# Kernel optimization log

Hardware: AMD Instinct MI355X
Metric: run time of the kernel (lower is better)

Reference implementation:

```python
import math
import jax, jax.numpy as jnp
from jax import lax
import numpy as np

D_MODEL = 2048
BATCH = 16
SEQ = 256
DEPTH = 2
DEC_BATCH = 2
DEC_SEQ = 4096
PAST_LEN = 512

GRID_W = 64
GDN_HEADS = 4
GDN_DK = 128
GDN_DV = 128
GDN_W = GDN_HEADS * GDN_DV
CONV_K = 4
CHUNK = 64
DIFF_HEADS = 8
DIFF_DQK = 64
DIFF_DV = 2 * DIFF_DQK
DIFF_QK_W = DIFF_HEADS * 2 * DIFF_DQK
DIFF_W = DIFF_HEADS * DIFF_DV
Q_BLOCK = 128
ROPE_BASE = 10000.0
POOL_WINDOWS = (2, 4, 8, 16)
POOL_GROUPS = len(POOL_WINDOWS)
POOL_GW = 128
POOL_W = POOL_GROUPS * POOL_GW
MIX_W = GDN_W + DIFF_W + POOL_W
D_FF = 5632
N_MOD = 9
EPS = 1e-6
IN_SPLIT_SIZES = (3 * GDN_W, GDN_W, 2 * GDN_HEADS, 2 * GDN_HEADS, DIFF_QK_W, DIFF_QK_W, DIFF_W, POOL_W)
IN_COLS = sum(IN_SPLIT_SIZES)
IN_SPLITS = tuple(int(s) for s in np.cumsum(IN_SPLIT_SIZES)[:-1])


def lambda_init(l):
    return 0.8 - 0.6 * math.exp(-0.3 * l)


def rmsnorm(x, g):
    xf = x.astype(jnp.float32)
    y = xf * lax.rsqrt(jnp.mean(xf * xf, axis=-1, keepdims=True) + EPS)
    return (y * g.astype(jnp.float32)).astype(x.dtype)


def l2norm(x):
    xf = x.astype(jnp.float32)
    return (xf * lax.rsqrt(jnp.sum(xf * xf, axis=-1, keepdims=True) + EPS)).astype(x.dtype)


def modulate(x, shift, scale):
    return x * (1.0 + scale) + shift


def swiglu(h, w_in, w_out):
    gate, up = jnp.split(h @ w_in, 2, axis=-1)
    return (jax.nn.silu(gate) * up) @ w_out


def short_conv(x, w):
    L = x.shape[1]
    left = CONV_K // 2
    xp = jnp.pad(x, ((0, 0), (left, CONV_K - 1 - left), (0, 0)))
    return sum(xp[:, j:j + L] * w[j] for j in range(CONV_K))


def axial_rope(x):
    L = x.shape[1]
    rows = L // GRID_W
    row = jnp.broadcast_to(jnp.arange(rows)[:, None], (rows, GRID_W)).reshape(L).astype(jnp.float32)
    col = jnp.broadcast_to(jnp.arange(GRID_W)[None, :], (rows, GRID_W)).reshape(L).astype(jnp.float32)
    half = DIFF_DQK // 2
    inv_freq = ROPE_BASE ** (-jnp.arange(0, half, 2, dtype=jnp.float32) / half)

    def rot(xa, pos):
        ang = pos[:, None] * inv_freq[None, :]
        cos = jnp.cos(ang)[None, :, None, None, :]
        sin = jnp.sin(ang)[None, :, None, None, :]
        x1, x2 = jnp.split(xa.astype(jnp.float32), 2, axis=-1)
        return jnp.concatenate([x1 * cos - x2 * sin, x1 * sin + x2 * cos], axis=-1)

    out = jnp.concatenate([rot(x[..., :half], row), rot(x[..., half:], col)], axis=-1)
    return out.astype(x.dtype)


def gdn_chunked(q, k, v, g, beta, s0):
    B, L, H, _ = q.shape
    n = L // CHUNK
    f32 = jnp.float32

    def to_chunks(t):
        t = t.astype(f32).reshape((B, n, CHUNK, H) + t.shape[3:])
        return jnp.moveaxis(t, 3, 2)

    qc, kc, vc = to_chunks(q), to_chunks(k), to_chunks(v)
    gc = jnp.cumsum(to_chunks(g), axis=-1)
    bc = to_chunks(beta)
    kb = kc * bc[..., None]
    vb = vc * bc[..., None]
    tri = jnp.tril(jnp.ones((CHUNK, CHUNK), bool))
    strict = jnp.tril(jnp.ones((CHUNK, CHUNK), bool), k=-1)
    decay = jnp.exp(jnp.where(tri, gc[..., :, None] - gc[..., None, :], -jnp.inf))
    lmat = jnp.where(strict, jnp.einsum('bnhid,bnhjd->bnhij', kb, kc) * decay, 0.0)
    eye = jnp.eye(CHUNK, dtype=f32)
    tmat = lax.linalg.triangular_solve(eye + lmat, jnp.broadcast_to(eye, lmat.shape),
                                       left_side=True, lower=True, unit_diagonal=True)
    u = jnp.einsum('bnhij,bnhjv->bnhiv', tmat, vb)
    w = jnp.einsum('bnhij,bnhjk->bnhik', tmat, kb * jnp.exp(gc)[..., None])
    a_intra = jnp.einsum('bnhid,bnhjd->bnhij', qc, kc) * decay
    qg = qc * jnp.exp(gc)[..., None]
    kd = kc * jnp.exp(gc[..., -1:] - gc)[..., None]
    glast = jnp.exp(gc[..., -1])

    def step(S, xs):
        u_i, w_i, qg_i, a_i, kd_i, gl_i = xs
        v_new = u_i - jnp.einsum('bhck,bhkv->bhcv', w_i, S)
        o = jnp.einsum('bhck,bhkv->bhcv', qg_i, S) + jnp.einsum('bhij,bhjv->bhiv', a_i, v_new)
        S = S * gl_i[..., None, None] + jnp.einsum('bhck,bhcv->bhkv', kd_i, v_new)
        return S, o

    xs = tuple(jnp.moveaxis(t, 1, 0) for t in (u, w, qg, a_intra, kd, glast))
    s_fin, o = lax.scan(step, s0.astype(f32), xs)
    o = o.transpose(1, 0, 3, 2, 4).reshape(B, L, H, v.shape[-1])
    return o.astype(v.dtype), s_fin


def diff_attention(q, k, v, lam):
    B, Lq, H = q.shape[:3]
    nb = Lq // Q_BLOCK
    qb = jnp.moveaxis(q.reshape(B, nb, Q_BLOCK, H, 2, DIFF_DQK), 1, 0)
    scale = DIFF_DQK ** -0.5

    def block(qi):
        s = jnp.einsum('bqhmd,bkhmd->bmhqk', qi, k, preferred_element_type=jnp.float32) * scale
        p = jax.nn.softmax(s, axis=-1)
        pd = p[:, 0] - lam * p[:, 1]
        return jnp.einsum('bhqk,bkhv->bqhv', pd.astype(v.dtype), v)

    o = lax.map(block, qb)
    return jnp.moveaxis(o, 0, 1).reshape(B, Lq, H, v.shape[-1])


def centred_mean(x, w):
    B, L, C = x.shape
    a = w // 2
    b = w - a - 1
    cs = jnp.concatenate([jnp.zeros((B, 1, C), jnp.float32), jnp.cumsum(x.astype(jnp.float32), axis=1)], axis=1)
    t = jnp.arange(L)
    lo = jnp.clip(t - a, 0, L)
    hi = jnp.clip(t + b + 1, 0, L)
    cnt = (hi - lo).astype(jnp.float32)
    return ((cs[:, hi] - cs[:, lo]) / cnt[None, :, None]).astype(x.dtype)


def token_mixing(h, lp, l, ctx):
    B, L, _ = h.shape
    proj = h @ lp['w_in']
    qkv, z, a, b, dq, dk, dv, pin = jnp.split(proj, IN_SPLITS, axis=-1)

    qkv = jax.nn.silu(short_conv(qkv, lp['gdn_conv']))
    gq, gk, gv = jnp.split(qkv, 3, axis=-1)
    gq = l2norm(gq.reshape(B, L, GDN_HEADS, GDN_DK)) * (GDN_DK ** -0.5)
    gk = l2norm(gk.reshape(B, L, GDN_HEADS, GDN_DK))
    gv = gv.reshape(B, L, GDN_HEADS, GDN_DV)
    a = a.reshape(B, L, 2, GDN_HEADS).astype(jnp.float32)
    g = -jnp.exp(lp['gdn_a_log'].astype(jnp.float32)) * jax.nn.softplus(a + lp['gdn_dt_bias'].astype(jnp.float32))
    beta = jax.nn.sigmoid(b.reshape(B, L, 2, GDN_HEADS).astype(jnp.float32))
    if ctx is None:
        s0 = jnp.zeros((B, 2, GDN_HEADS, GDN_DK, GDN_DV), jnp.float32)
    else:
        s0 = ctx[2]
    flip = lambda t: jnp.flip(t, axis=1)
    o_f, s_f = gdn_chunked(gq, gk, gv, g[:, :, 0], beta[:, :, 0], s0[:, 0])
    o_b, s_b = gdn_chunked(flip(gq), flip(gk), flip(gv), flip(g[:, :, 1]), flip(beta[:, :, 1]), s0[:, 1])
    o_gdn = rmsnorm(o_f + flip(o_b), lp['gdn_norm']) * jax.nn.silu(z.reshape(B, L, GDN_HEADS, GDN_DV))

    dq = dq.reshape(B, L, DIFF_HEADS, 2, DIFF_DQK)
    dk = dk.reshape(B, L, DIFF_HEADS, 2, DIFF_DQK)
    dv = dv.reshape(B, L, DIFF_HEADS, DIFF_DV)
    if ctx is None:
        keys, vals, queries = dk, dv, dq
    else:
        ck = ctx[0].reshape(B, -1, DIFF_HEADS, 2, DIFF_DQK)
        keys = jnp.concatenate([ck, axial_rope(dk)], axis=1)
        vals = jnp.concatenate([ctx[1], dv], axis=1)
        queries = axial_rope(dq)
    lam_vec = lp['diff_lam'].astype(jnp.float32)
    lam_init = lambda_init(l)
    lam = jnp.exp(jnp.sum(lam_vec[0] * lam_vec[1])) - jnp.exp(jnp.sum(lam_vec[2] * lam_vec[3])) + lam_init
    o_diff = rmsnorm(diff_attention(queries, keys, vals, lam), lp['diff_norm']) * (1.0 - lam_init)

    pg = pin.reshape(B, L, POOL_GROUPS, POOL_GW)
    pooled = jnp.stack([centred_mean(pg[:, :, i], w) - pg[:, :, i] for i, w in enumerate(POOL_WINDOWS)], axis=2)
    o_pool = jnp.einsum('blgc,gcd->blgd', pooled, lp['pool_w']).reshape(B, L, POOL_W) * lp['pool_scale']

    cat = jnp.concatenate([o_gdn.reshape(B, L, GDN_W), o_diff.reshape(B, L, DIFF_W), o_pool], axis=-1)
    out = cat @ lp['w_out']
    if ctx is None:
        ctx_out = (dk.reshape(B, L, DIFF_HEADS, 2 * DIFF_DQK), dv, jnp.stack([s_f, s_b], axis=1).astype(h.dtype))
    else:
        ctx_out = None
    return out, ctx_out


def trunk_layer(x, cond, lp, l, ctx):
    ada = jax.nn.silu(cond) @ lp['w_ada'] + lp['b_ada']
    sh1, sc1, g1, shm, scm, gm, sh2, sc2, g2 = [t[:, None, :] for t in jnp.split(ada, N_MOD, axis=-1)]
    h = modulate(rmsnorm(x, lp['norm_ffn1']), sh1, sc1)
    x = x + 0.5 * g1 * swiglu(h, lp['ffn1_in'], lp['ffn1_out'])
    h = modulate(rmsnorm(x, lp['norm_mix']), shm, scm)
    mixed, ctx_out = token_mixing(h, lp, l, ctx)
    x = x + gm * mixed
    h = modulate(rmsnorm(x, lp['norm_ffn2']), sh2, sc2)
    x = x + 0.5 * g2 * swiglu(h, lp['ffn2_in'], lp['ffn2_out'])
    return x, ctx_out


def setup_inputs(seed: int = 0) -> dict:
    key = jax.random.key(seed)
    ks = jax.random.split(key, 32)
    f32 = jnp.float32
    nrm = lambda k, shape, s: jax.random.normal(k, shape, f32) * s
    gain = lambda k, shape: 1.0 + 0.02 * jax.random.normal(k, shape, f32)
    dt = jnp.exp(jax.random.uniform(ks[15], (DEPTH, 2, GDN_HEADS), f32, math.log(1e-3), math.log(1e-1)))
    return {
        'x_prompt': nrm(ks[0], (BATCH, SEQ, D_MODEL), 1.0),
        'x_sample': nrm(ks[1], (DEC_BATCH, DEC_SEQ, D_MODEL), 1.0),
        'c': nrm(ks[2], (DEC_BATCH, D_MODEL), 1.0),
        'cache_k': nrm(ks[3], (DEC_BATCH, DEPTH, PAST_LEN, DIFF_HEADS, 2 * DIFF_DQK), 1.0),
        'cache_v': nrm(ks[4], (DEC_BATCH, DEPTH, PAST_LEN, DIFF_HEADS, DIFF_DV), 1.0),
        'state_gdn': nrm(ks[5], (DEC_BATCH, DEPTH, 2, GDN_HEADS, GDN_DK, GDN_DV), 0.3),
        'c_ctx': nrm(ks[6], (D_MODEL,), 1.0),
        'w_ada': nrm(ks[7], (DEPTH, D_MODEL, N_MOD * D_MODEL), 0.3 * D_MODEL ** -0.5),
        'b_ada': nrm(ks[8], (DEPTH, N_MOD * D_MODEL), 0.02),
        'norm_ffn1': gain(ks[9], (DEPTH, D_MODEL)),
        'ffn1_in': nrm(ks[10], (DEPTH, D_MODEL, 2 * D_FF), D_MODEL ** -0.5),
        'ffn1_out': nrm(ks[11], (DEPTH, D_FF, D_MODEL), D_FF ** -0.5),
        'norm_mix': gain(ks[12], (DEPTH, D_MODEL)),
        'w_in': nrm(ks[13], (DEPTH, D_MODEL, IN_COLS), D_MODEL ** -0.5),
        'gdn_conv': nrm(ks[14], (DEPTH, CONV_K, 3 * GDN_W), CONV_K ** -0.5),
        'gdn_a_log': jnp.log(jax.random.uniform(ks[16], (DEPTH, 2, GDN_HEADS), f32, 1.0, 16.0)),
        'gdn_dt_bias': dt + jnp.log(-jnp.expm1(-dt)),
        'gdn_norm': gain(ks[17], (DEPTH, GDN_DV)),
        'diff_lam': nrm(ks[18], (DEPTH, 4, DIFF_DQK), 0.1),
        'diff_norm': gain(ks[19], (DEPTH, DIFF_DV)),
        'pool_w': nrm(ks[20], (DEPTH, POOL_GROUPS, POOL_GW, POOL_GW), POOL_GW ** -0.5),
# ... rest of the reference not shown
```

## Files before the change

### kernel.hip

```cpp
#include <hip/hip_runtime.h>
#include <cstdio>
#include <cstdint>
namespace pg8 {
#define PG8_LAS __attribute__((address_space(3)))
typedef unsigned short bf16_t;
typedef short bf16x8 __attribute__((ext_vector_type(8)));
typedef float f32x4 __attribute__((ext_vector_type(4)));
typedef unsigned u32x4 __attribute__((ext_vector_type(4)));
constexpr int BM = 256, BK = 64, HALF = 128, HTB = HALF * BK * 2  , STAGE_BYTES = 8 * HTB, NXCD = 8, WGM = 8;

__host__ __device__ __forceinline__ int lds_byte(int r, int c) { const int st = (r >> 4) * 2 + (c >> 5), rr = r & 15, cc = c & 31, ob = rr * 64 + cc * 2; return st * 1024 + (ob ^ (((ob >> 9) & 1) << 5)); }
__host__ __device__ __forceinline__ void stage_rc(int b, int& R, int& C) { const int st = b / 1024, sb = b % 1024, swz = sb ^ (((sb >> 9) & 1) << 5); R = (st >> 1) * 16 + swz / 64; C = (st & 1) * 32 + (swz % 64) / 2; }
__host__ __device__ __forceinline__ int perm32(int rho) { const int n = rho >> 4, i = rho & 15; return 8 * (i >> 2) + 4 * n + (i & 3); }

struct Unit { int pm, pn, half; };
struct Gemm { const bf16_t* A; const bf16_t* Bt; int M, N, K, pad; };

struct StaticOrder {
    int nM, nN, nwg, G, c, nfull, halves;
    __host__ __device__ __forceinline__ void init(int M, int N, int G_, int c_, int bm = BM) { nM = M / bm; nN = N / BM; nwg = nM * nN; G = G_; c = c_; nfull = (nwg / G) * G; const int rem = nwg - nfull; halves = (bm == BM && rem > 0 && 2 * rem <= G) ? 1 : 0; }
    __host__ __device__ __forceinline__ bool next(int i, Unit& u) const {
        long L = (long)i * G + c; u.half = 0;
        if (halves && L >= nfull) { if (L >= nfull + G) return false; L = nfull + (c >> 1); u.half = 1 + (c & 1); }
        if (L >= nwg) return false;
// ... 35 lines not shown
        f32x4 gv[2][2];
#pragma unroll
        for (int bj = 0; bj < 2; ++bj)
#pragma unroll
            for (int n = 0; n < 2; ++n) gv[bj][n] = *(const f32x4*)(gp + bj * HALF + n * 16) * coef;
#pragma unroll
        for (int ai = 0; ai < 2; ++ai) { if (ai == 1 && u.half) break;
#pragma unroll
            for (int m = 0; m < 4; ++m) { float* rowp = X + (size_t)(row0 + ai * HALF + m * 16) * ldc + col0;
#pragma unroll
                for (int bj = 0; bj < 2; ++bj)
#pragma unroll
                    for (int n = 0; n < 2; ++n) { f32x4* p = (f32x4*)(rowp + bj * HALF + n * 16); *p = *p + gv[bj][n] * acc[ai][bj][m][n]; } } }
    }
};
struct EpiResidTQ {
    static constexpr bool PERM = false, AFTER_DRAIN = false;
    float* X; const float* R0; const float* R1; const float* gate; int ldc, cond_stride; float coef; int pad;
    __device__ __forceinline__ void operator()(const f32x4 (&acc)[2][2][4][2], const Unit& u, int wr, int wc, int fr, int fq) const {
        const int rbase = u.pm * 192, col0 = u.pn * BM + wc * 32 + 4 * fq;
        constexpr int AI[6] = {0, 0, 0, 0, 1, 1}, MM[6] = {0, 1, 2, 3, 0, 1};
        int cur_cond; f32x4 gv[2][2];
        { const int rg0 = rbase + wr * 64; cur_cond = rg0 < 4096 ? 0 : (rg0 < 8192 ? 1 : 2); const float* gp = gate + (size_t)cur_cond * cond_stride + col0;
#pragma unroll
          for (int bj = 0; bj < 2; ++bj)
#pragma unroll
              for (int n = 0; n < 2; ++n) gv[bj][n] = *(const f32x4*)(gp + bj * HALF + n * 16) * coef; }
#pragma unroll
        for (int hb = 0; hb < 2; ++hb) {
            f32x4 xin[3][2][2];
#pragma unroll
            for (int q = 0; q < 3; ++q) { const int g = 3 * hb + q, rg = rbase + (AI[g] ? HALF + wr * 32 : wr * 64) + MM[g] * 16; const float* rowp = (rg < 4096 ? R0 + (size_t)(rg + fr) * ldc : R1 + (size_t)(rg + fr - 4096) * ldc) + col0;
#pragma unroll
                for (int bj = 0; bj < 2; ++bj)
#pragma unroll
                    for (int n = 0; n < 2; ++n) xin[q][bj][n] = *(const f32x4*)(rowp + bj * HALF + n * 16); }
#pragma unroll
            for (int q = 0; q < 3; ++q) { const int g = 3 * hb + q, rg = rbase + (AI[g] ? HALF + wr * 32 : wr * 64) + MM[g] * 16, cond = rg < 4096 ? 0 : (rg < 8192 ? 1 : 2);
                if (cond != cur_cond) { cur_cond = cond; const float* gp = gate + (size_t)cond * cond_stride + col0;
#pragma unroll
                    for (int bj = 0; bj < 2; ++bj)
#pragma unroll
                        for (int n = 0; n < 2; ++n) gv[bj][n] = *(const f32x4*)(gp + bj * HALF + n * 16) * coef; }
                float* rowp = X + (size_t)(rg + fr) * ldc + col0;
#pragma unroll
                for (int bj = 0; bj < 2; ++bj)
#pragma unroll
                    for (int n = 0; n < 2; ++n) *(f32x4*)(rowp + bj * HALF + n * 16) = xin[q][bj][n] + gv[bj][n] * acc[AI[g]][bj][MM[g]][n]; }
        }
    }
};
struct EpiProj {
    static constexpr bool PERM = true, AFTER_DRAIN = false;
    bf16_t* P; float* AB; float* CK; float* CV;
    __device__ __forceinline__ void operator()(const f32x4 (&acc)[2][2][4][2], const Unit& u, int wr, int wc, int fr, int fq) const {
        const int row0 = u.pm * BM + wr * 64 + fr + (u.half == 2 ? HALF : 0), col0 = u.pn * BM + wc * 32 + 8 * fq;
        if (u.pn < 22) {
            const bool cache = u.pm < 16 && u.pn >= 12 && u.pn < 20;
            float* cp = (u.pn < 16 ? CK : CV) + ((size_t)(u.pm * 2) * 256 + (row0 & 255)) * 1024 + (u.pn & 3) * 256 + wc * 32 + 8 * fq;
            bf16_t* rowp = P + (size_t)row0 * 5632 + col0;
#pragma unroll
            for (int ai = 0; ai < 2; ++ai) { if (ai == 1 && u.half) break;
#pragma unroll
                for (int m = 0; m < 4; ++m) {
#pragma unroll
                    for (int bj = 0; bj < 2; ++bj) { const f32x4 v0 = acc[ai][bj][m][0], v1 = acc[ai][bj][m][1];
                        u32x4 w; w.x = cvt_pk_bf16(v0[0], v0[1]); w.y = cvt_pk_bf16(v0[2], v0[3]); w.z = cvt_pk_bf16(v1[0], v1[1]); w.w = cvt_pk_bf16(v1[2], v1[3]);
                        *(u32x4*)(rowp + bj * HALF) = w;
                        if (cache) { *(f32x4*)(cp + bj * HALF) = v0; *(f32x4*)(cp + bj * HALF + 4) = v1; } }
                    rowp += (m == 3 ? (HALF - 48) : 16) * 5632; cp += (m == 3 ? (HALF - 48) : 16) * 1024; asm volatile("" : "+v"(rowp), "+v"(cp)); } }
        } else {
            if (wc == 0 && fq < 2) {
#pragma unroll
                for (int ai = 0; ai < 2; ++ai) { if (ai == 1 && u.half) break;
#pragma unroll
                    for (int m = 0; m < 4; ++m) { float* rowp = AB + (size_t)(row0 + ai * HALF + m * 16) * 16 + 8 * fq;
                        *(f32x4*)rowp = acc[ai][0][m][0]; *(f32x4*)(rowp + 4) = acc[ai][0][m][1]; } }
            }
        }
    }
};
template <class Epi, class Sched, bool ALIGN_EPI = false, bool SP2 = false, bool TQ = false>
__device__ __forceinline__ void gemm_phase(PG8_LAS unsigned char* lds, const Gemm g, const Sched& S, const Epi& E, const int tid) {
    const int wid = __builtin_amdgcn_readfirstlane(tid >> 6), lane = tid & 63, wr = wid >> 2, wc = wid & 3, fr = lane & 15, fq = lane >> 4;
    const int K = g.K, nt = K / BK;
    unsigned voffA[2], voffB[2];
#pragma unroll
    for (int i = 0; i < 2; ++i) { int R, C; stage_rc(tid * 16 + i * 8192, R, C); const int Rb = Epi::PERM ? ((R & ~31) + perm32(R & 31)) : R;
        voffA[i] = (unsigned)(R * K + C) * 2u; voffB[i] = (unsigned)(Rb * K + C) * 2u; }
    const size_t kstep = (size_t)(BK * 2);
    const size_t hstep = (size_t)HALF * K * 2;
    const size_t tstep = 2 * hstep;
    const size_t tstepA = TQ ? (size_t)192 * K * 2 : tstep;
    const unsigned ldsw = (unsigned)wid * 1024u;
    const int aoff = lds_byte(wr * 64 + fr, fq * 8), boff = lds_byte(wc * 32 + fr, fq * 8);
    const int aoff1 = TQ ? lds_byte(wr * 32 + fr, fq * 8) : aoff;
#define PG8_SA(b, h) (((b) * 2 + (h)) * HTB)
#define PG8_SB(b, h) ((4 + (b) * 2 + (h)) * HTB)
#define PG8_STAGE(bufoff, gbase, voff) do { _Pragma("unroll") for (int _i = 0; _i < 2; ++_i) \
        __builtin_amdgcn_global_load_lds((const unsigned*)((const char*)(gbase) + (voff)[_i]), (PG8_LAS unsigned*)(lds + (bufoff) + ldsw + _i * 8192), 16, 0, 0); } while (0)
#define PG8_STAGE_A1(bufoff, gbase, voff) do { if constexpr (TQ) __builtin_amdgcn_global_load_lds((const unsigned*)((const char*)(gbase) + (voff)[0]), (PG8_LAS unsigned*)(lds + (bufoff) + ldsw), 16, 0, 0); else PG8_STAGE(bufoff, gbase, voff); } while (0)
#define PG8_LDA(dst, b, h) do { _Pragma("unroll") for (int m = 0; m < 4; ++m) _Pragma("unroll") for (int k = 0; k < 2; ++k) dst[m][k] = *(const PG8_LAS bf16x8*)(lds + PG8_SA(b, h) + aoff + m * 2048 + k * 1024); } while (0)
#define PG8_LDA2(dst, b, h) do { if constexpr (TQ) { _Pragma("unroll") for (int m = 0; m < 2; ++m) _Pragma("unroll") for (int k = 0; k < 2; ++k) dst[m][k] = *(const PG8_LAS bf16x8*)(lds + PG8_SA(b, h) + aoff1 + m * 2048 + k * 1024); } else PG8_LDA(dst, b, h); } while (0)
#define PG8_LDB(dst, b, h) do { _Pragma("unroll") for (int n = 0; n < 2; ++n) _Pragma("unroll") for (int k = 0; k < 2; ++k) dst[n][k] = *(const PG8_LAS bf16x8*)(lds + PG8_SB(b, h) + boff + n * 2048 + k * 1024); } while (0)
#define PG8_MMA(ai, bj, At, Bt) do { __builtin_amdgcn_s_setprio(1); _Pragma("unroll") for (int m = 0; m < 4; ++m) _Pragma("unroll") for (int n = 0; n < 2; ++n) _Pragma("unroll") for (int k = 0; k < 2; ++k) \
        acc[ai][bj][m][n] = __builtin_amdgcn_mfma_f32_16x16x32_bf16(Bt[n][k], At[m][k], acc[ai][bj][m][n], 0, 0, 0); __builtin_amdgcn_s_setprio(0); } while (0)
#define PG8_MMA2(ai, bj, At, Bt) do { if constexpr (TQ) { __builtin_amdgcn_s_setprio(1); _Pragma("unroll") for (int m = 0; m < 2; ++m) _Pragma("unroll") for (int n = 0; n < 2; ++n) _Pragma("unroll") for (int k = 0; k < 2; ++k) \
        acc[ai][bj][m][n] = __builtin_amdgcn_mfma_f32_16x16x32_bf16(Bt[n][k], At[m][k], acc[ai][bj][m][n], 0, 0, 0); __builtin_amdgcn_s_setprio(0); } else PG8_MMA(ai, bj, At, Bt); } while (0)
#define PG8_WAIT_V(n) asm volatile("s_waitcnt vmcnt(" #n ")" ::: "memory")
#define PG8_WAIT_V8 do { if constexpr (TQ) PG8_WAIT_V(7); else PG8_WAIT_V(8); } while (0)
#define PG8_WAIT_L(n) asm volatile("s_waitcnt lgkmcnt(" #n ")" ::: "memory")
#define PG8_BAR __builtin_amdgcn_s_barrier()
#define PG8_SCHED __builtin_amdgcn_sched_barrier(0)
    Unit cur, nxt; int ui = 0;
    if (!S.next(0, cur)) return;
    f32x4 acc[2][2][4][2];
#pragma unroll
    for (int a = 0; a < 2; ++a)
#pragma unroll
        for (int b = 0; b < 2; ++b)
#pragma unroll
            for (int m = 0; m < 4; ++m)
#pragma unroll
// ... 282 lines not shown
    const f32x4_t* xr = (const f32x4_t*)xrow + lane;
    const f32x4_t* gp = (const f32x4_t*)gain + lane; const f32x4_t* sh = (const f32x4_t*)(shift + (size_t)cond * ADA_N) + lane; const f32x4_t* sc = (const f32x4_t*)(scale + (size_t)cond * ADA_N) + lane;
    f32x4_t v[8], gq[8], aq[8], bq[8]; float ss = 0.f;
#pragma unroll
    for (int j = 0; j < 8; ++j) v[j] = xr[64 * j];
#pragma unroll
    for (int j = 0; j < 8; ++j) { gq[j] = gp[64 * j]; aq[j] = sh[64 * j]; bq[j] = sc[64 * j]; }
#pragma unroll
    for (int j = 0; j < 8; ++j) ss += (v[j].x * v[j].x + v[j].y * v[j].y) + (v[j].z * v[j].z + v[j].w * v[j].w);
    const float rstd = rsqrtf(wave_sum(ss, lane) * (1.0f / D) + EPS);
    if (xcopy) { f32x4_t* xc = (f32x4_t*)(xcopy + (size_t)row * D) + lane;
#pragma unroll
        for (int j = 0; j < 8; ++j) xc[64 * j] = v[j]; }
    unsigned long long* o8 = (unsigned long long*)(H + (size_t)row * D) + lane;
#pragma unroll
    for (int j = 0; j < 8; ++j) { const f32x4_t g = gq[j], a = aq[j], b = bq[j]; const f32x4_t y = v[j] * rstd * g * (b + 1.0f) + a;
        o8[64 * j] = (unsigned long long)pk2(y.x, y.y) | ((unsigned long long)pk2(y.z, y.w) << 32); }
}
__device__ __forceinline__ void final_norm_row(const float* __restrict__ X, int row, const float* __restrict__ gain, float* __restrict__ out, int lane) {
    const f32x4_t* xr = (const f32x4_t*)(X + (size_t)row * D) + lane; const f32x4_t* gp = (const f32x4_t*)gain + lane;
    f32x4_t v[8], gq[8]; float ss = 0.f;
#pragma unroll
    for (int j = 0; j < 8; ++j) v[j] = xr[64 * j];
#pragma unroll
    for (int j = 0; j < 8; ++j) gq[j] = gp[64 * j];
#pragma unroll
    for (int j = 0; j < 8; ++j) ss += (v[j].x * v[j].x + v[j].y * v[j].y) + (v[j].z * v[j].z + v[j].w * v[j].w);
    const float rstd = rsqrtf(wave_sum(ss, lane) * (1.0f / D) + EPS);
    f32x4_t* o = (f32x4_t*)(out + (size_t)row * D) + lane;
#pragma unroll
    for (int j = 0; j < 8; ++j) o[64 * j] = v[j] * rstd * gq[j];
}
__device__ __forceinline__ void unpack8(u32x4_t w, float (&f)[8]) { f[0] = __uint_as_float(w.x << 16); f[1] = __uint_as_float(w.x & 0xffff0000u); f[2] = __uint_as_float(w.y << 16); f[3] = __uint_as_float(w.y & 0xffff0000u);
    f[4] = __uint_as_float(w.z << 16); f[5] = __uint_as_float(w.z & 0xffff0000u); f[6] = __uint_as_float(w.w << 16); f[7] = __uint_as_float(w.w & 0xffff0000u); }
__device__ __forceinline__ u32x4_t pack8f(const float (&f)[8]) { u32x4_t w; w.x = pk2(f[0], f[1]); w.y = pk2(f[2], f[3]); w.z = pk2(f[4], f[5]); w.w = pk2(f[6], f[7]); return w; }
__device__ __forceinline__ void rope_load(int r, const bf16_t* __restrict__ P, int lane, u32x4_t (&xr)[4]) {
    const size_t prow = (size_t)(MCTX + r) * PROJW;
#pragma unroll
    for (int i = 0; i < 2; ++i) { const int task = lane + 64 * i, which = task >> 6, grp = (task >> 1) & 31, hj = task & 1, col = grp * 32 + 8 * hj;
        const bf16_t* src = P + prow + (which ? 3072 : 2048) + col; xr[2 * i] = *(const u32x4_t*)src; xr[2 * i + 1] = *(const u32x4_t*)(src + 16); }
}
__device__ __forceinline__ void rope_finish(int r, const u32x4_t (&xr)[4], bf16_t* __restrict__ QB, bf16_t* __restrict__ KB, const LAS float* tab, int lane) {
    const int b = r >> 12, t = r & 4095;
#pragma unroll
    for (int i = 0; i < 2; ++i) { const int task = lane + 64 * i, which = task >> 6, grp = (task >> 1) & 31, hj = task & 1, col = grp * 32 + 8 * hj;
        const int pos = (grp & 1) ? (t & 63) : (t >> 6);
        float x1[8], x2[8], o1[8], o2[8]; unpack8(xr[2 * i], x1); unpack8(xr[2 * i + 1], x2);
        const LAS float* tp = tab + (pos * 16 + 8 * hj) * 2;
#pragma unroll
        for (int e = 0; e < 8; ++e) { const float cs = tp[2 * e], sn = tp[2 * e + 1]; o1[e] = x1[e] * cs - x2[e] * sn; o2[e] = x1[e] * sn + x2[e] * cs; }
        bf16_t* dst = which ? KB + ((size_t)b * LK_LAT + PAST + t) * 1024 + col : QB + (size_t)r * 1024 + col;
        *(u32x4_t*)dst = pack8f(o1); *(u32x4_t*)(dst + 16) = pack8f(o2); }
}
__device__ __forceinline__ void pool_row(int row, const bf16_t* __restrict__ P, bf16_t* __restrict__ CAT, int lane) {
    int seq0, L, t; row_geom(row, seq0, L, t);
    const int w = 2 << (lane >> 4), a = w >> 1, bb = w - a - 1, lo = t - a < 0 ? 0 : t - a, hi = t + bb + 1 > L ? L : t + bb + 1;
    float s[8], x[8]; u32x4_t tap[16];
#pragma unroll
    for (int o = 0; o < 16; ++o) { const int tt = t + o - 8; tap[o] = *(const u32x4_t*)(P + (size_t)(seq0 + ((tt >= lo && tt < hi) ? tt : t)) * PROJW + 5120 + 8 * lane); }
#pragma unroll
    for (int e = 0; e < 8; ++e) s[e] = 0.f;
#pragma unroll
    for (int o = 0; o < 16; ++o) { const int tt = t + o - 8; const float wgt = (tt >= lo && tt < hi) ? 1.0f : 0.0f; float v[8]; unpack8(tap[o], v);
#pragma unroll
        for (int e = 0; e < 8; ++e) s[e] += v[e] * wgt; }
    unpack8(*(const u32x4_t*)(P + (size_t)row * PROJW + 5120 + 8 * lane), x);
    const float inv = 1.0f / (float)(hi - lo);
#pragma unroll
    for (int e = 0; e < 8; ++e) s[e] = s[e] * inv - x[e];
    *(u32x4_t*)(CAT + (size_t)row * D + 1536 + 8 * lane) = pack8f(s);
}
__device__ __forceinline__ void gdn_out_row(int row, const float* __restrict__ OF, const float* __restrict__ OB, const bf16_t* __restrict__ P, const float* __restrict__ gnorm, bf16_t* __restrict__ CAT, int lane) {
    const size_t o = (size_t)row * 512 + 8 * lane; const int c0 = 8 * (lane & 15);
    const f32x4_t f0 = *(const f32x4_t*)(OF + o), f1 = *(const f32x4_t*)(OF + o + 4), b0 = *(const f32x4_t*)(OB + o), b1 = *(const f32x4_t*)(OB + o + 4);
    const u32x4_t zr = *(const u32x4_t*)(P + (size_t)row * PROJW + 1536 + 8 * lane);
    const f32x4_t g0 = *(const f32x4_t*)(gnorm + c0), g1 = *(const f32x4_t*)(gnorm + c0 + 4);
    const f32x4_t x0 = f0 + b0, x1 = f1 + b1;
    float ss = ((x0.x * x0.x + x0.y * x0.y) + (x0.z * x0.z + x0.w * x0.w)) + ((x1.x * x1.x + x1.y * x1.y) + (x1.z * x1.z + x1.w * x1.w));
    ss += lane_get(ss, lane ^ 1); ss += lane_get(ss, lane ^ 2); ss += lane_get(ss, lane ^ 4); ss += lane_get(ss, lane ^ 8);
    const float r = rsqrtf(ss * (1.0f / 128.0f) + EPS);
    float z[8], y[8]; unpack8(zr, z);
    y[0] = x0.x * r * g0.x * silu(z[0]); y[1] = x0.y * r * g0.y * silu(z[1]); y[2] = x0.z * r * g0.z * silu(z[2]); y[3] = x0.w * r * g0.w * silu(z[3]);
    y[4] = x1.x * r * g1.x * silu(z[4]); y[5] = x1.y * r * g1.y * silu(z[5]); y[6] = x1.z * r * g1.z * silu(z[6]); y[7] = x1.w * r * g1.w * silu(z[7]);
    *(u32x4_t*)(CAT + (size_t)row * D + 8 * lane) = pack8f(y);
}
constexpr int GBLK_W = 0, GBLK_Q = 16384, GBLK_K = 32768, GBLK_A = 49152, GBLK_U = 57344, GBLK_GL = 90112, GBLK_BYTES = 92160, GBLK_DMA = 57344;
constexpr size_t WS_GBLK = 974 * MiB;
static_assert(WS_GBLK + (size_t)1536 * GBLK_BYTES <= 1152 * MiB, "gdn blocks");
typedef short bf16x8_t __attribute__((ext_vector_type(8)));
typedef __bf16 bf16x2v_t __attribute__((ext_vector_type(2)));
typedef float f32x2v_t __attribute__((ext_vector_type(2)));
__device__ __forceinline__ unsigned cvt2(float lo, float hi) { f32x2v_t v = {lo, hi}; bf16x2v_t b = __builtin_convertvector(v, bf16x2v_t); return __builtin_bit_cast(unsigned, b); }
__device__ __forceinline__ bf16x8_t pack8(f32x4_t a, f32x4_t b) { u32x4_t w; w.x = cvt2(a.x, a.y); w.y = cvt2(a.z, a.w); w.z = cvt2(b.x, b.y); w.w = cvt2(b.z, b.w); return __builtin_bit_cast(bf16x8_t, w); }
__device__ __forceinline__ int img_byte(int r, int c) { const int st = (r >> 4) * 2 + (c >> 5), rr = r & 15, cc = c & 31, ob = rr * 64 + cc * 2; return st * 1024 + (ob ^ (((ob >> 9) & 1) << 5)); }
__device__ __forceinline__ int posinv(int x) { const int g = x & ~31, y = x & 31; return g + 8 * ((y >> 2) & 3) + 4 * (y >> 4) + (y & 3); }
__device__ __forceinline__ int gdn_block_index(int b, int dir, int h, int n, bool lat) { return lat ? 512 + (((b * 2 + dir) * 4 + h) * 64 + n) : ((b * 2 + dir) * 4 + h) * 4 + n; }

__device__ __forceinline__ void gdn_prep_item(int item, const bf16_t* __restrict__ P, const float* __restrict__ AB, const float* __restrict__ conv, const float* __restrict__ a_log, const float* __restrict__ dt_bias,
                                              unsigned char* __restrict__ gblk, LAS unsigned char* lds, int tid) {
    asm volatile("" : "+v"(tid));
    int vz = 0; asm volatile("" : "+v"(vz));
    LAS float* kf = (LAS float*)lds + vz; LAS float* vf = kf + 64 * 132; LAS unsigned char* R2 = (LAS unsigned char*)(vf + 64 * 132); LAS float* R3 = (LAS float*)(R2 + 32768); LAS float* sm = R3 + 8192;
    int b, nb, h, seq0, NC; bool lat;
    if (item < 256) { lat = false; b = item >> 4; nb = (item >> 2) & 3; h = item & 3; seq0 = b * 256; NC = 4; }
    else { const int i2 = item - 256; lat = true; b = i2 >> 8; nb = (i2 >> 2) & 63; h = i2 & 3; seq0 = MCTX + b * 4096; NC = 64; }
    const int t0 = nb * 64, Lseq = NC * 64;
    unsigned char* blk0 = gblk + (size_t)gdn_block_index(b, 0, h, nb, lat) * GBLK_BYTES;
    unsigned char* blk1 = gblk + (size_t)gdn_block_index(b, 1, h, NC - 1 - nb, lat) * GBLK_BYTES;
    const int lane = tid & 63, wave = tid >> 6, fr = lane & 15, fq = lane >> 4;
    __syncthreads();
    u32x4_t xr[6][4];
#pragma unroll
    for (int i = 0; i < 6; ++i) { const int id = tid + 512 * i, c = id / 48, r48 = id - c * 48, part = r48 >> 4, ch8 = (r48 & 15) * 8, tok = t0 + c, col = part * 512 + h * 128 + ch8;
#pragma unroll
        for (int j = 0; j < 4; ++j) { const int tt = tok + j - 2; const bool ok = tt >= 0 && tt < Lseq; xr[i][j] = *(const u32x4_t*)(P + (size_t)(seq0 + (ok ? tt : tok)) * PROJW + col); } }
#pragma unroll
    for (int i = 0; i < 6; ++i) { const int id = tid + 512 * i, c = id / 48, r48 = id - c * 48, part = r48 >> 4, ch8 = (r48 & 15) * 8, tok = t0 + c, col = part * 512 + h * 128 + ch8;
        float acc[8];
#pragma unroll
// ... 368 lines not shown
        const float* src; int ld, Kdst, mode, nblk, r; size_t wofs;
        if (d < DM1) { r = d; src = ka->in[10] + (size_t)D * NFF; ld = NFF; wofs = W_1IN; Kdst = D; mode = 1; nblk = NFF / 32; }
        else if (d < DM2) { r = d - DM1; src = ka->in[11] + (size_t)DFF * D; ld = D; wofs = W_1OUT; Kdst = DFF; mode = 0; nblk = D / 32; }
        else if (d < DM3) { r = d - DM2; src = ka->in[13] + (size_t)D * IN_COLS; ld = IN_COLS; wofs = W_IN; Kdst = D; mode = 2; nblk = NPROJ / 32; }
        else if (d < DM4) { r = d - DM3; src = ka->in[24] + (size_t)D * NFF; ld = NFF; wofs = W_2IN; Kdst = D; mode = 1; nblk = NFF / 32; }
        else if (d < DM5) { r = d - DM4; src = ka->in[22] + (size_t)D * D; ld = D; wofs = W_OUT; Kdst = D; mode = 0; nblk = D / 32; }
        else { r = d - DM5; src = ka->in[25] + (size_t)DFF * D; ld = D; wofs = W_2OUT; Kdst = DFF; mode = 0; nblk = D / 32; }
        tr_item(src, ld, (bf16_t*)(W1 + wofs), Kdst, mode, r, nblk, scr, lane, nullptr, nullptr); }
}
#define PHASE_IDS FRESH_LDS; const int tid = fresh_tid_w(wave_s), lane = tid & 63, wave = __builtin_amdgcn_readfirstlane(tid >> 6), gw = wg * NWAVES + wave; (void)lane; (void)gw; (void)lds
#define PHASE_PTRS KArgs ka = fresh_args(); unsigned char* const ws = ka->ws; float* const out = ka->out; (void)out; \
    float* const ADA = (float*)(ws + WS_ADA); float* const LAM = (float*)(ws + WS_LAM); float* const X = (float*)(ws + WS_X); bf16_t* const H = (bf16_t*)(ws + WS_H); bf16_t* const CAT = (bf16_t*)(ws + WS_CAT); \
    bf16_t* const ACT = (bf16_t*)(ws + WS_ACT); bf16_t* const P = (bf16_t*)(ws + WS_PROJ); float* const AB = (float*)(ws + WS_AB); float* const GQ = (float*)(ws + WS_GQ); float* const GK = (float*)(ws + WS_GK); \
    float* const GV = (float*)(ws + WS_GV); float* const GG = (float*)(ws + WS_GG); float* const GB = (float*)(ws + WS_GB); float* const OF = (float*)(ws + WS_OF); float* const OB = (float*)(ws + WS_OB); \
    bf16_t* const QB = (bf16_t*)(ws + WS_QB); bf16_t* const KB = (bf16_t*)(ws + WS_KB); bf16_t* const VTL = (bf16_t*)(ws + WS_VTL); bf16_t* const VTC = (bf16_t*)(ws + WS_VTC); \
    const unsigned char* const Wl = ws + WS_W + (size_t)l * W_LAYER; const float* const ada = ADA + (size_t)l * 3 * ADA_N; \
    (void)LAM; (void)X; (void)H; (void)CAT; (void)ACT; (void)P; (void)AB; (void)GQ; (void)GK; (void)GV; (void)GG; (void)GB; (void)OF; (void)OB; (void)QB; (void)KB; (void)VTL; (void)VTC; (void)Wl; (void)ada
__global__ void __launch_bounds__(NWAVES * 64, 2) mega_fwd(Args a) {
    extern __shared__ __attribute__((aligned(16))) unsigned char lds_raw[];
    LAS unsigned char* const lds0 = (LAS unsigned char*)lds_raw;
#define FRESH_LDS LAS unsigned char* lds = lds0; asm volatile("" : "+s"(lds))
    const int G = gridDim.x, wg = blockIdx.x, NGW = G * NWAVES, wave_s = __builtin_amdgcn_readfirstlane(threadIdx.x >> 6);
    if (threadIdx.x < 64) ((LAS unsigned*)(lds0 + LDS_MISC))[threadIdx.x] = 0u;
    __syncthreads();
    (void)xcd_barrier_post((unsigned*)(a.ws + WS_CTL) + CW_BAR, (volatile LAS unsigned*)(lds0 + LDS_MISC + 32));
#define GRID_BARRIER() do { FRESH_LDS; KArgs kb_ = fresh_args(); XcdBarrier b_; b_.bar = (unsigned*)(kb_->ws + WS_CTL) + CW_BAR; b_.x = xb_xcc_id(); b_.st = (volatile LAS unsigned*)(lds + LDS_MISC + 32); xcd_barrier(b_, fresh_tid_w(wave_s)); } while (0)

    { PHASE_IDS; KArgs ka = fresh_args(); Ptrs p;
      p.x_prompt = ka->in[0]; p.x_sample = ka->in[1]; p.c = ka->in[2]; p.cache_k = ka->in[3]; p.cache_v = ka->in[4]; p.state_gdn = ka->in[5]; p.c_ctx = ka->in[6]; p.w_ada = ka->in[7]; p.b_ada = ka->in[8];
      p.norm_ffn1 = ka->in[9]; p.ffn1_in = ka->in[10]; p.ffn1_out = ka->in[11]; p.norm_mix = ka->in[12]; p.w_in = ka->in[13]; p.gdn_conv = ka->in[14]; p.gdn_a_log = ka->in[15]; p.gdn_dt_bias = ka->in[16];
      p.gdn_norm = ka->in[17]; p.diff_lam = ka->in[18]; p.diff_norm = ka->in[19]; p.pool_w = ka->in[20]; p.pool_scale = ka->in[21]; p.w_out = ka->in[22]; p.norm_ffn2 = ka->in[23]; p.ffn2_in = ka->in[24];
      p.ffn2_out = ka->in[25]; p.final_norm = ka->in[26];
      ph_prologue(p, ka->ws, lds, gw, NGW, wave, lane, tid); }
    GRID_BARRIER();

    for (int l = 0; l < DEPTH; ++l) {
        { PHASE_IDS; PHASE_PTRS; const float* x_prompt = ka->in[0]; const float* x_sample = ka->in[1]; const float* gain = ka->in[9] + l * D;
          for (int row = gw; row < M; row += NGW) {
            const float* xrow = (l == 0) ? (row < MCTX ? x_prompt + (size_t)row * D : x_sample + (size_t)(row - MCTX) * D) : X + (size_t)row * D;
            norm_row(xrow, row, gain, ada + 0 * D, ada + 1 * D, H, nullptr, lane);
        } }
        GRID_BARRIER();
        { FRESH_LDS; PHASE_PTRS; pg8::Gemm g{H, (const bf16_t*)(Wl + W_1IN), M, NFF, D, 0}; pg8::StaticOrder S; S.init(M, NFF, G, wg); pg8::EpiSwiglu E{ACT, DFF, 0};
          pg8::gemm_phase<pg8::EpiSwiglu, pg8::StaticOrder, true, true>(lds, g, S, E, fresh_tid_w(wave_s)); }
        if (G == 256 && wg >= 128) { __syncthreads(); PHASE_IDS; KArgs ka = fresh_args(); tail_convert(ka, lds, l ? DSEG3 : DSEG0, l ? DSEG4 : DSEG1, (wg - 128) * NWAVES + wave, 128 * NWAVES, wave, lane); }
        GRID_BARRIER();
        { FRESH_LDS; PHASE_PTRS; pg8::Gemm g{ACT, (const bf16_t*)(Wl + W_1OUT), M, D, DFF, 0}; pg8::StaticOrder S; S.init(M, D, G, wg, 192); const float* r0_ = l == 0 ? ka->in[0] : X; const float* r1_ = l == 0 ? ka->in[1] : X + (size_t)4096 * D; pg8::EpiResidTQ E{X, r0_, r1_, ada + 2 * D, D, ADA_N, 0.5f, 0};
          pg8::gemm_phase<pg8::EpiResidTQ, pg8::StaticOrder, true, true, true>(lds, g, S, E, fresh_tid_w(wave_s)); }
        GRID_BARRIER();
        { PHASE_IDS; PHASE_PTRS; const float* gain = ka->in[12] + l * D;
          for (int row = gw; row < M; row += NGW) norm_row(X + (size_t)row * D, row, gain, ada + 3 * D, ada + 4 * D, H, nullptr, lane); }
        GRID_BARRIER();
        { FRESH_LDS; PHASE_PTRS; pg8::Gemm g{H, (const bf16_t*)(Wl + W_IN), M, NPROJ, D, 0}; pg8::StaticOrder S; S.init(M, NPROJ, G, wg);
          pg8::EpiProj E{P, AB, out + OUT_CK + (size_t)l * 256 * 1024, out + OUT_CV + (size_t)l * 256 * 1024};
          pg8::gemm_phase<pg8::EpiProj, pg8::StaticOrder, true, true>(lds, g, S, E, fresh_tid_w(wave_s)); }
        if (G == 256 && wg >= 160) { __syncthreads(); PHASE_IDS; KArgs ka = fresh_args(); tail_convert(ka, lds, l ? DSEG4 : DSEG1, l ? DSEG5 : DSEG2, (wg - 160) * NWAVES + wave, 96 * NWAVES, wave, lane); }
        GRID_BARRIER();
        { PHASE_IDS; PHASE_PTRS; const float* cache_k = ka->in[3]; const float* cache_v = ka->in[4]; const float* conv = ka->in[14] + (size_t)l * 4 * 1536; const float* a_log = ka->in[15] + l * 8; const float* dt_bias = ka->in[16] + l * 8;
          for (int item = wg; item < 768; item += G) gdn_prep_item(item, P, AB, conv, a_log, dt_bias, ws + WS_GBLK, lds, tid);
          __syncthreads();
          LAS float* tab = (LAS float*)lds;
          for (int i = tid; i < 1024; i += NWAVES * 64) { float sn, cs; sincosf((float)(i >> 4) * __expf(-(float)(i & 15) * 0.5756462732485114f), &sn, &cs); tab[2 * i] = cs; tab[2 * i + 1] = sn; }
          __syncthreads();
          for (int row = gw; row < M + 2 * PAST + 1664; row += NGW) {
            if (row < M) {
                u32x4_t xr[4];
                if (row >= MCTX) rope_load(row - MCTX, P, lane, xr);
                pool_row(row, P, CAT, lane);
                if (row >= MCTX) rope_finish(row - MCTX, xr, QB, KB, tab, lane);
            } else if (row < M + 2 * PAST) {
                const int r = row - M, b = r >> 9, kk = r & 511; const size_t sidx = (((size_t)b * DEPTH + l) * PAST + kk) * 1024, d = ((size_t)b * LK_LAT + kk) * 1024;
#pragma unroll
                for (int i = 0; i < 2; ++i) { const f32x4_t v0 = *(const f32x4_t*)(cache_k + sidx + 8 * (lane + 64 * i)), v1 = *(const f32x4_t*)(cache_k + sidx + 8 * (lane + 64 * i) + 4);
                    u32x4_t w; w.x = pk2(v0.x, v0.y); w.y = pk2(v0.z, v0.w); w.z = pk2(v1.x, v1.y); w.w = pk2(v1.z, v1.w); *(u32x4_t*)(KB + d + 8 * (lane + 64 * i)) = w; }
            } else {
                const int it = row - (M + 2 * PAST);
                if (it < 1152) { const int b = it / 576, r2 = it - b * 576, h = r2 / 72, kblk = r2 - h * 72; bf16_t* dst = VTL + ((size_t)(b * 8 + h) * 128) * LK_LAT + 64 * kblk;
                    if (kblk < 8) vt_item_f32(cache_v + (((size_t)b * DEPTH + l) * PAST + 64 * kblk) * 1024 + h * 128, 1024, dst, LK_LAT, lane);
                    else vt_item_bf16(P + (size_t)(MCTX + b * 4096 + 64 * (kblk - 8)) * PROJW + 4096 + h * 128, PROJW, dst, LK_LAT, lane); }
                else { const int i2 = it - 1152, b = i2 >> 5, h = (i2 >> 2) & 7, kblk = i2 & 3;
                    vt_item_bf16(P + (size_t)(b * 256 + 64 * kblk) * PROJW + 4096 + h * 128, PROJW, VTC + ((size_t)(b * 8 + h) * 128) * 256 + 64 * kblk, 256, lane); }
            }
          } }
        GRID_BARRIER();
        { PHASE_IDS; PHASE_PTRS; const float* state_gdn = ka->in[5];
          for (int ci = wg; ci < 144; ci += G) gdn_scan_chain(ci < 16 ? 128 + ci : ci - 16, ws + WS_GBLK, OF, OB, state_gdn, out + OUT_ST, l, lds, tid); }
        { PHASE_IDS; PHASE_PTRS; const float* dnorm = ka->in[19] + l * 128; unsigned* qhead = (unsigned*)(ws + WS_CTL) + CW_QUEUE + 64 * l; LAS unsigned* qslot = (LAS unsigned*)(lds + LDS_MISC + 64);
          bool lat_open = wg >= 16 || G < 32;
          for (;;) {
            __syncthreads();
            if (tid == 0) { unsigned it = 0xffffffffu; if (lat_open) { it = atomicAdd(qhead, 1u); if (it >= 1088u) it = 0xffffffffu; } if (it == 0xffffffffu) { it = atomicAdd(qhead + 128, 1u); it = it < 512u ? it + 1088u : 0xffffffffu; } *qslot = it; }
            __syncthreads();
            const unsigned item = *qslot;
            if (item >= 1600u) break;
            if (item >= 1088u) lat_open = false;
            const bf16_t *aQ, *aK, *aV; int ldq, ldk, ldv, nb, qrow0, hh; float* part = nullptr;
            if (item < 1088u) { const unsigned fu = item < 960u ? item : 960u + ((item - 960u) >> 1); const int kh = item < 960u ? -1 : (int)((item - 960u) & 1u);
                const int b = fu >> 9, h = (fu >> 6) & 7, qb = fu & 63; qrow0 = MCTX + b * 4096 + 64 * qb; hh = h;
                aQ = QB + (size_t)(b * 4096 + 64 * qb) * 1024 + h * 128; ldq = 1024; aK = KB + (size_t)b * LK_LAT * 1024 + h * 128; ldk = 1024; aV = VTL + ((size_t)(b * 8 + h) * 128) * LK_LAT; ldv = LK_LAT; nb = LK_LAT / 64;
                if (kh >= 0) { nb = LK_LAT / 128; aK += (size_t)kh * (LK_LAT / 2) * 1024; aV += (size_t)kh * (LK_LAT / 2); part = (float*)(ws + WS_ACT) + (size_t)((fu - 960u) * 2u + (unsigned)kh) * PART_STRIDE; } }
            else { const int i2 = item - 1088, b = i2 >> 5, h = (i2 >> 2) & 7, qb = i2 & 3; qrow0 = b * 256 + 64 * qb; hh = h;
                aQ = P + (size_t)qrow0 * PROJW + 2048 + h * 128; ldq = PROJW; aK = P + (size_t)(b * 256) * PROJW + 3072 + h * 128; ldk = PROJW; aV = VTC + ((size_t)(b * 8 + h) * 128) * 256; ldv = 256; nb = 4; }
            attn_unit(aQ, ldq, aK, ldk, aV, ldv, nb, LAM + 2 * l, dnorm, CAT + (size_t)qrow0 * D + 512 + hh * 128, lds, tid, part);
        } }
        GRID_BARRIER();
        { PHASE_IDS; PHASE_PTRS; const float* gnorm = ka->in[17] + l * 128;
          for (int row = gw; row < M; row += NGW) gdn_out_row(row, OF, OB, P, gnorm, CAT, lane);
          for (int row = gw; row < 4096; row += NGW) attn_merge_row(row, (const float*)(ws + WS_ACT), LAM + 2 * l, ka->in[19] + l * 128, CAT, lane); }
        GRID_BARRIER();
        { FRESH_LDS; PHASE_PTRS; pg8::Gemm g{CAT, (const bf16_t*)(Wl + W_OUT), M, D, D, 0}; pg8::StaticOrder S; S.init(M, D, G, wg, 192); pg8::EpiResidTQ E{X, X, X + (size_t)4096 * D, ada + 5 * D, D, ADA_N, 1.0f, 0};
          pg8::gemm_phase<pg8::EpiResidTQ, pg8::StaticOrder, true, true, true>(lds, g, S, E, fresh_tid_w(wave_s)); }
        GRID_BARRIER();
        { PHASE_IDS; PHASE_PTRS; const float* gain = ka->in[23] + l * D;
          for (int row = gw; row < M; row += NGW) norm_row(X + (size_t)row * D, row, gain, ada + 6 * D, ada + 7 * D, H, nullptr, lane); }
        GRID_BARRIER();
        { FRESH_LDS; PHASE_PTRS; pg8::Gemm g{H, (const bf16_t*)(Wl + W_2IN), M, NFF, D, 0}; pg8::StaticOrder S; S.init(M, NFF, G, wg); pg8::EpiSwiglu E{ACT, DFF, 0};
          pg8::gemm_phase<pg8::EpiSwiglu, pg8::StaticOrder, true, true>(lds, g, S, E, fresh_tid_w(wave_s)); }
        if (G == 256 && wg >= 128) { __syncthreads(); PHASE_IDS; KArgs ka = fresh_args(); tail_convert(ka, lds, l ? DSEG5 : DSEG2, l ? DSEG6 : DSEG3, (wg - 128) * NWAVES + wave, 128 * NWAVES, wave, lane); }
        GRID_BARRIER();
        { FRESH_LDS; PHASE_PTRS; pg8::Gemm g{ACT, (const bf16_t*)(Wl + W_2OUT), M, D, DFF, 0}; pg8::StaticOrder S; S.init(M, D, G, wg, 192); pg8::EpiResidTQ E{X, X, X + (size_t)4096 * D, ada + 8 * D, D, ADA_N, 0.5f, 0};
          pg8::gemm_phase<pg8::EpiResidTQ, pg8::StaticOrder, true, true, true>(lds, g, S, E, fresh_tid_w(wave_s)); }
        GRID_BARRIER();
// ... 23 lines not shown
```

Measured before the change: 5.407 ms.

## Move context K/V cache stores out of projection epilogue and pipeline pool rows

```diff
diff --git a/kernel.hip b/kernel.hip
--- a/kernel.hip
+++ b/kernel.hip
@@ -111,12 +111,10 @@
 };
 struct EpiProj {
     static constexpr bool PERM = true, AFTER_DRAIN = false;
-    bf16_t* P; float* AB; float* CK; float* CV;
+    bf16_t* P; float* AB;
     __device__ __forceinline__ void operator()(const f32x4 (&acc)[2][2][4][2], const Unit& u, int wr, int wc, int fr, int fq) const {
         const int row0 = u.pm * BM + wr * 64 + fr + (u.half == 2 ? HALF : 0), col0 = u.pn * BM + wc * 32 + 8 * fq;
         if (u.pn < 22) {
-            const bool cache = u.pm < 16 && u.pn >= 12 && u.pn < 20;
-            float* cp = (u.pn < 16 ? CK : CV) + ((size_t)(u.pm * 2) * 256 + (row0 & 255)) * 1024 + (u.pn & 3) * 256 + wc * 32 + 8 * fq;
             bf16_t* rowp = P + (size_t)row0 * 5632 + col0;
 #pragma unroll
             for (int ai = 0; ai < 2; ++ai) { if (ai == 1 && u.half) break;
@@ -125,9 +123,8 @@
 #pragma unroll
                     for (int bj = 0; bj < 2; ++bj) { const f32x4 v0 = acc[ai][bj][m][0], v1 = acc[ai][bj][m][1];
                         u32x4 w; w.x = cvt_pk_bf16(v0[0], v0[1]); w.y = cvt_pk_bf16(v0[2], v0[3]); w.z = cvt_pk_bf16(v1[0], v1[1]); w.w = cvt_pk_bf16(v1[2], v1[3]);
-                        *(u32x4*)(rowp + bj * HALF) = w;
-                        if (cache) { *(f32x4*)(cp + bj * HALF) = v0; *(f32x4*)(cp + bj * HALF + 4) = v1; } }
-                    rowp += (m == 3 ? (HALF - 48) : 16) * 5632; cp += (m == 3 ? (HALF - 48) : 16) * 1024; asm volatile("" : "+v"(rowp), "+v"(cp)); } }
+                        *(u32x4*)(rowp + bj * HALF) = w; }
+                    rowp += (m == 3 ? (HALF - 48) : 16) * 5632; asm volatile("" : "+v"(rowp)); } }
         } else {
             if (wc == 0 && fq < 2) {
 #pragma unroll
@@ -516,19 +513,23 @@
         bf16_t* dst = which ? KB + ((size_t)b * LK_LAT + PAST + t) * 1024 + col : QB + (size_t)r * 1024 + col;
         *(u32x4_t*)dst = pack8f(o1); *(u32x4_t*)(dst + 16) = pack8f(o2); }
 }
-__device__ __forceinline__ void pool_row(int row, const bf16_t* __restrict__ P, bf16_t* __restrict__ CAT, int lane) {
+__device__ __forceinline__ void pool_load(int row, const bf16_t* __restrict__ P, int lane, u32x4_t (&tap)[16]) {
     int seq0, L, t; row_geom(row, seq0, L, t);
     const int w = 2 << (lane >> 4), a = w >> 1, bb = w - a - 1, lo = t - a < 0 ? 0 : t - a, hi = t + bb + 1 > L ? L : t + bb + 1;
-    float s[8], x[8]; u32x4_t tap[16];
 #pragma unroll
     for (int o = 0; o < 16; ++o) { const int tt = t + o - 8; tap[o] = *(const u32x4_t*)(P + (size_t)(seq0 + ((tt >= lo && tt < hi) ? tt : t)) * PROJW + 5120 + 8 * lane); }
+}
+__device__ __forceinline__ void pool_finish(int row, const u32x4_t (&tap)[16], bf16_t* __restrict__ CAT, int lane) {
+    int seq0, L, t; row_geom(row, seq0, L, t);
+    const int w = 2 << (lane >> 4), a = w >> 1, bb = w - a - 1, lo = t - a < 0 ? 0 : t - a, hi = t + bb + 1 > L ? L : t + bb + 1;
+    float s[8], x[8];
 #pragma unroll
     for (int e = 0; e < 8; ++e) s[e] = 0.f;
 #pragma unroll
     for (int o = 0; o < 16; ++o) { const int tt = t + o - 8; const float wgt = (tt >= lo && tt < hi) ? 1.0f : 0.0f; float v[8]; unpack8(tap[o], v);
 #pragma unroll
         for (int e = 0; e < 8; ++e) s[e] += v[e] * wgt; }
-    unpack8(*(const u32x4_t*)(P + (size_t)row * PROJW + 5120 + 8 * lane), x);
+    unpack8(tap[8], x);
     const float inv = 1.0f / (float)(hi - lo);
 #pragma unroll
     for (int e = 0; e < 8; ++e) s[e] = s[e] * inv - x[e];
@@ -1003,7 +1004,7 @@
           for (int row = gw; row < M; row += NGW) norm_row(X + (size_t)row * D, row, gain, ada + 3 * D, ada + 4 * D, H, nullptr, lane); }
         GRID_BARRIER();
         { FRESH_LDS; PHASE_PTRS; pg8::Gemm g{H, (const bf16_t*)(Wl + W_IN), M, NPROJ, D, 0}; pg8::StaticOrder S; S.init(M, NPROJ, G, wg);
-          pg8::EpiProj E{P, AB, out + OUT_CK + (size_t)l * 256 * 1024, out + OUT_CV + (size_t)l * 256 * 1024};
+          pg8::EpiProj E{P, AB};
           pg8::gemm_phase<pg8::EpiProj, pg8::StaticOrder, true, true>(lds, g, S, E, fresh_tid_w(wave_s)); }
         if (G == 256 && wg >= 160) { __syncthreads(); PHASE_IDS; KArgs ka = fresh_args(); tail_convert(ka, lds, l ? DSEG4 : DSEG1, l ? DSEG5 : DSEG2, (wg - 160) * NWAVES + wave, 96 * NWAVES, wave, lane); }
         GRID_BARRIER();
@@ -1013,12 +1014,34 @@
           LAS float* tab = (LAS float*)lds;
           for (int i = tid; i < 1024; i += NWAVES * 64) { float sn, cs; sincosf((float)(i >> 4) * __expf(-(float)(i & 15) * 0.5756462732485114f), &sn, &cs); tab[2 * i] = cs; tab[2 * i + 1] = sn; }
           __syncthreads();
-          for (int row = gw; row < M + 2 * PAST + 1664; row += NGW) {
-            if (row < M) {
-                u32x4_t xr[4];
-                if (row >= MCTX) rope_load(row - MCTX, P, lane, xr);
-                pool_row(row, P, CAT, lane);
-                if (row >= MCTX) rope_finish(row - MCTX, xr, QB, KB, tab, lane);
+          for (int row = gw; row < M; row += 2 * NGW) {
+              const int rA = row, rB = row + NGW; const bool hasB = rB < M;
+              u32x4_t xa[4], ta[16], tb[16];
+              if (rA >= MCTX) rope_load(rA - MCTX, P, lane, xa);
+              else {
+#pragma unroll
+                  for (int i = 0; i < 2; ++i) { xa[2 * i] = *(const u32x4_t*)(P + (size_t)rA * PROJW + 3072 + 8 * (lane + 64 * i)); xa[2 * i + 1] = *(const u32x4_t*)(P + (size_t)rA * PROJW + 4096 + 8 * (lane + 64 * i)); } }
+              pool_load(rA, P, lane, ta); pool_load(hasB ? rB : rA, P, lane, tb);
+              __builtin_amdgcn_sched_barrier(0);
+              pool_finish(rA, ta, CAT, lane);
+              __builtin_amdgcn_sched_barrier(0);
+#pragma unroll
+              for (int q = 0; q < 2; ++q) { const int rr = q ? rB : rA; if (q && !hasB) break;
+                  if (q) { if (rr >= MCTX) rope_load(rr - MCTX, P, lane, xa);
+                      else {
+#pragma unroll
+                          for (int i = 0; i < 2; ++i) { xa[2 * i] = *(const u32x4_t*)(P + (size_t)rr * PROJW + 3072 + 8 * (lane + 64 * i)); xa[2 * i + 1] = *(const u32x4_t*)(P + (size_t)rr * PROJW + 4096 + 8 * (lane + 64 * i)); } }
+                      pool_finish(rB, tb, CAT, lane); __builtin_amdgcn_sched_barrier(0); }
+                  if (rr >= MCTX) rope_finish(rr - MCTX, xa, QB, KB, tab, lane);
+                  else { float* ck = out + OUT_CK + (((size_t)(rr >> 8) * 2 + l) * 256 + (rr & 255)) * 1024; float* cv = out + OUT_CV + (((size_t)(rr >> 8) * 2 + l) * 256 + (rr & 255)) * 1024;
+#pragma unroll
+                      for (int i = 0; i < 2; ++i) { float fk[8], fv[8]; unpack8(xa[2 * i], fk); unpack8(xa[2 * i + 1], fv);
+                          *(f32x4_t*)(ck + 8 * (lane + 64 * i)) = (f32x4_t){fk[0], fk[1], fk[2], fk[3]}; *(f32x4_t*)(ck + 8 * (lane + 64 * i) + 4) = (f32x4_t){fk[4], fk[5], fk[6], fk[7]};
+                          *(f32x4_t*)(cv + 8 * (lane + 64 * i)) = (f32x4_t){fv[0], fv[1], fv[2], fv[3]}; *(f32x4_t*)(cv + 8 * (lane + 64 * i) + 4) = (f32x4_t){fv[4], fv[5], fv[6], fv[7]}; } }
+                  __builtin_amdgcn_sched_barrier(0); }
+          }
+          for (int row = M + gw; row < M + 2 * PAST + 1664; row += NGW) {
+            if (false) {
             } else if (row < M + 2 * PAST) {
                 const int r = row - M, b = r >> 9, kk = r & 511; const size_t sidx = (((size_t)b * DEPTH + l) * PAST + kk) * 1024, d = ((size_t)b * LK_LAT + kk) * 1024;
 #pragma unroll
```

Measured after the change: 5.374 ms. Within noise of the previous version (-0.6%).
